# Performance work log

Measured on AMD Instinct MI355X. Metric: run time of the kernel, lower is better.

Reference implementation:

```python
import math
import jax
import jax.numpy as jnp
from jax import lax
import numpy as np

D_MODEL = 1024
BATCH = 4
SEQ = 8192
DEPTH = 2

GRID_W = 64
HEAD_DIM = 64
N_BRANCH = 4
BRANCH_W = 256
Q_BLOCK = 128
ROPE_THETA = 10000.0
EPS = 1e-6
NEG_INF = -1e30

MLA_HEADS = 4
MLA_Q_LORA = 256
MLA_KV_LORA = 128
MLA_NOPE = 64
MLA_ROPE = 32
MLA_V = 64

GQA_HEADS = 4
GQA_KV_HEADS = 2

DIL_PATTERNS = ((128, 1), (512, 4), (2048, 16))
DIL_GROUPS = 3
DIL_HEADS = 4

WIN_HEADS = 4
WIN_KV_HEADS = 2
WIN_HALF = 128
WIN_BLOCK = 128

T5_BUCKETS = 32
T5_MAX_DIST = 1024
T5_HEADS = DIL_GROUPS * DIL_HEADS + WIN_HEADS

IN_WIDTHS = (
    MLA_Q_LORA, MLA_KV_LORA, MLA_ROPE,
    GQA_HEADS * HEAD_DIM, GQA_KV_HEADS * HEAD_DIM, GQA_KV_HEADS * HEAD_DIM,
    DIL_GROUPS * DIL_HEADS * HEAD_DIM, DIL_GROUPS * DIL_HEADS * HEAD_DIM, DIL_GROUPS * DIL_HEADS * HEAD_DIM,
    WIN_HEADS * HEAD_DIM, WIN_KV_HEADS * HEAD_DIM, WIN_KV_HEADS * HEAD_DIM,
    N_BRANCH * BRANCH_W,
    N_BRANCH * D_MODEL,
)
IN_WIDTH = sum(IN_WIDTHS)


def rms_norm(x, g):
    xf = x.astype(jnp.float32)
    y = xf * lax.rsqrt(jnp.mean(xf * xf, axis=-1, keepdims=True) + EPS)
    return (y * g.astype(jnp.float32)).astype(x.dtype)


def rope_angles(pos, dim):
    inv = ROPE_THETA ** (-jnp.arange(0, dim, 2, dtype=jnp.float32) / dim)
    return pos.astype(jnp.float32)[:, None] * inv[None, :]


def apply_rope(x, ang):
    half = x.shape[-1] // 2
    xf = x.astype(jnp.float32)
    cos = jnp.cos(ang)[None, :, None, :]
    sin = jnp.sin(ang)[None, :, None, :]
    x1, x2 = xf[..., :half], xf[..., half:]
    return jnp.concatenate([x1 * cos - x2 * sin, x1 * sin + x2 * cos], axis=-1).astype(x.dtype)


def axial_rope(x, ang_row, ang_col):
    half = x.shape[-1] // 2
    return jnp.concatenate([apply_rope(x[..., :half], ang_row), apply_rope(x[..., half:], ang_col)], axis=-1)


def t5_bucket(rel):
    nb = T5_BUCKETS // 2
    max_exact = nb // 2
    n = jnp.abs(rel)
    nf = jnp.maximum(n, 1).astype(jnp.float32)
    large = max_exact + (jnp.log(nf / max_exact) / math.log(T5_MAX_DIST / max_exact)
                         * (nb - max_exact)).astype(jnp.int32)
    large = jnp.minimum(large, nb - 1)
    return jnp.where(rel > 0, nb, 0) + jnp.where(n < max_exact, n, large)


def band_t5_bias(table, block, stride, head_lo, hk, g):
    offs = jnp.arange(3 * block)[None, :] - block - jnp.arange(block)[:, None]
    bias = table[t5_bucket(offs * stride)][..., head_lo:head_lo + hk * g]
    return jnp.transpose(bias, (2, 0, 1)).reshape(hk, g, block, 3 * block).astype(jnp.float32)


def dense_attention(q, k, v):
    b, s, hk, g, d = q.shape
    scale = d ** -0.5
    nblk = s // Q_BLOCK
    qb = jnp.moveaxis(q.reshape(b, nblk, Q_BLOCK, hk, g, d), 1, 0)

    def attend(q_blk):
        logits = jnp.einsum("bqkgd,bskd->bkgqs", q_blk, k).astype(jnp.float32) * scale
        p = jax.nn.softmax(logits, axis=-1).astype(v.dtype)
        return jnp.einsum("bkgqs,bskd->bqkgd", p, v)

    out = lax.map(attend, qb)
    return jnp.moveaxis(out, 0, 1).reshape(b, s, hk, g, v.shape[-1])


def banded_attention(q, k, v, half_window, block, bias, sink):
    b, L, hk, g, d = q.shape
    dv = v.shape[-1]
    scale = d ** -0.5
    nblk = -(-L // block)
    lp = nblk * block
    pad = lp - L
    qp = jnp.pad(q, ((0, 0), (0, pad), (0, 0), (0, 0), (0, 0)))
    kp = jnp.pad(k, ((0, 0), (block, block + pad), (0, 0), (0, 0)))
    vp = jnp.pad(v, ((0, 0), (block, block + pad), (0, 0), (0, 0)))
    valid = jnp.pad(jnp.ones((L,), dtype=bool), (block, block + pad)).reshape(nblk + 2, block)
    kb = kp.reshape(b, nblk + 2, block, hk, d)
    vb = vp.reshape(b, nblk + 2, block, hk, dv)
    kband = jnp.concatenate([kb[:, :-2], kb[:, 1:-1], kb[:, 2:]], axis=2)
    vband = jnp.concatenate([vb[:, :-2], vb[:, 1:-1], vb[:, 2:]], axis=2)
    kvalid = jnp.concatenate([valid[:-2], valid[1:-1], valid[2:]], axis=1)
    offs = jnp.arange(3 * block)[None, :] - block - jnp.arange(block)[:, None]
    mask = (jnp.abs(offs) <= half_window)[None, :, :] & kvalid[:, None, :]
    qb = qp.reshape(b, nblk, block, hk, g, d)
    logits = jnp.einsum("bnqkgd,bnskd->bnkgqs", qb, kband).astype(jnp.float32) * scale + bias
    logits = jnp.where(mask[None, :, None, None], logits, NEG_INF)
    m = jnp.max(logits, axis=-1, keepdims=True)
    if sink is not None:
        sk = sink.astype(jnp.float32)[None, None, :, :, None, None]
        m = jnp.maximum(m, sk)
        e = jnp.exp(logits - m)
        ssum = jnp.sum(e, axis=-1, keepdims=True) + jnp.exp(sk - m)
    else:
        e = jnp.exp(logits - m)
        ssum = jnp.sum(e, axis=-1, keepdims=True)
    p = (e / ssum).astype(v.dtype)
    out = jnp.einsum("bnkgqs,bnskd->bnqkgd", p, vband).reshape(b, lp, hk, g, dv)[:, :L]
    lse = (m + jnp.log(ssum))[..., 0]
    lse = jnp.transpose(lse, (0, 1, 4, 2, 3)).reshape(b, lp, hk, g)[:, :L]
    return out, lse


def dilated_group(q, k, v, dilation, half_steps, bias):
    b, s, h, d = q.shape
    L = s // dilation

    def to_sub(t):
        return t.reshape(b, L, dilation, h, d).transpose(0, 2, 1, 3, 4).reshape(b * dilation, L, h, d)

    out, lse = banded_attention(to_sub(q)[:, :, :, None, :], to_sub(k), to_sub(v),
                                half_steps, half_steps, bias, None)
    out = out[:, :, :, 0].reshape(b, dilation, L, h, d).transpose(0, 2, 1, 3, 4).reshape(b, s, h, d)
    lse = lse[..., 0].reshape(b, dilation, L, h).transpose(0, 2, 1, 3).reshape(b, s, h)
    return out, lse


def setup_inputs(seed: int = 0) -> dict:
    key = jax.random.key(seed)
    ks = jax.random.split(key, 16)
    f32 = jnp.float32

    def nrm(k, shape, scale):
        return jax.random.normal(k, shape, f32) * scale

    def gain(k, shape):
        return 1.0 + 0.05 * jax.random.normal(k, shape, f32)

    return {
        "x": nrm(ks[0], (BATCH, SEQ, D_MODEL), 1.0),
        "norm_g": gain(ks[1], (DEPTH, D_MODEL)),
        "w_in": nrm(ks[2], (DEPTH, D_MODEL, IN_WIDTH), D_MODEL ** -0.5),
        "mla_q_norm_g": gain(ks[3], (DEPTH, MLA_Q_LORA)),
        "mla_kv_norm_g": gain(ks[4], (DEPTH, MLA_KV_LORA)),
        "w_mla_q_up": nrm(ks[5], (DEPTH, MLA_Q_LORA, MLA_HEADS * (MLA_NOPE + MLA_ROPE)), MLA_Q_LORA ** -0.5),
        "w_mla_kv_up": nrm(ks[6], (DEPTH, MLA_KV_LORA, MLA_HEADS * (MLA_NOPE + MLA_V)), MLA_KV_LORA ** -0.5),
        "gqa_q_norm_g": gain(ks[7], (DEPTH, HEAD_DIM)),
        "gqa_k_norm_g": gain(ks[8], (DEPTH, HEAD_DIM)),
        "win_sink": nrm(ks[9], (DEPTH, WIN_HEADS), 0.5),
        "t5_table": nrm(ks[10], (T5_BUCKETS, T5_HEADS), 0.2),
        "w_branch": nrm(ks[11], (DEPTH, N_BRANCH, BRANCH_W, D_MODEL), BRANCH_W ** -0.5),
        "w_out": nrm(ks[12], (DEPTH, D_MODEL, D_MODEL), D_MODEL ** -0.5),
        "final_norm_g": gain(ks[13], (D_MODEL,)),
    }


def reference(x, norm_g, w_in, mla_q_norm_g, mla_kv_norm_g, w_mla_q_up, w_mla_kv_up,
              gqa_q_norm_g, gqa_k_norm_g, win_sink, t5_table, w_branch, w_out, final_norm_g):
    b, s, _ = x.shape
    rows = s // GRID_W
    pos = jnp.arange(s, dtype=jnp.int32)
    row_idx = jnp.repeat(jnp.arange(rows, dtype=jnp.int32), GRID_W)
    col_idx = jnp.tile(jnp.arange(GRID_W, dtype=jnp.int32), rows)
    ang_1d = rope_angles(pos, MLA_ROPE)
    ang_row = rope_angles(row_idx, HEAD_DIM // 2)
    ang_col = rope_angles(col_idx, HEAD_DIM // 2)

    dil_bias = [band_t5_bias(t5_table, w // (2 * r), r, gi * DIL_HEADS, DIL_HEADS, 1)
                for gi, (w, r) in enumerate(DIL_PATTERNS)]
    g_win = WIN_HEADS // WIN_KV_HEADS
    win_bias = band_t5_bias(t5_table, WIN_BLOCK, 1, DIL_GROUPS * DIL_HEADS, WIN_KV_HEADS, g_win)
    split_at = np.cumsum(IN_WIDTHS)[:-1].tolist()
    g_gqa = GQA_HEADS // GQA_KV_HEADS

    for l in range(DEPTH):
        xn = rms_norm(x, norm_g[l])
        proj = xn @ w_in[l]
        (a_q, a_kv, a_kr, b_q, b_k, b_v, c_q, c_k, c_v,
         d_q, d_k, d_v, gate_path, merge_logits) = jnp.split(proj, split_at, axis=-1)

        cq = rms_norm(a_q, mla_q_norm_g[l])
        qa = (cq @ w_mla_q_up[l]).reshape(b, s, MLA_HEADS, MLA_NOPE + MLA_ROPE)
        q_a = jnp.concatenate([qa[..., :MLA_NOPE], apply_rope(qa[..., MLA_NOPE:], ang_1d)], axis=-1)
        ckv = rms_norm(a_kv, mla_kv_norm_g[l])
        kv = (ckv @ w_mla_kv_up[l]).reshape(b, s, MLA_HEADS, MLA_NOPE + MLA_V)
        k_rope = apply_rope(a_kr[:, :, None, :], ang_1d)
        k_a = jnp.concatenate([kv[..., :MLA_NOPE],
                               jnp.broadcast_to(k_rope, (b, s, MLA_HEADS, MLA_ROPE))], axis=-1)
        y_a = dense_attention(q_a[:, :, :, None, :], k_a, kv[..., MLA_NOPE:]).reshape(b, s, MLA_HEADS * MLA_V)

        q_b = axial_rope(rms_norm(b_q.reshape(b, s, GQA_HEADS, HEAD_DIM), gqa_q_norm_g[l]), ang_row, ang_col)
        k_b = axial_rope(rms_norm(b_k.reshape(b, s, GQA_KV_HEADS, HEAD_DIM), gqa_k_norm_g[l]), ang_row, ang_col)
        y_b = dense_attention(q_b.reshape(b, s, GQA_KV_HEADS, g_gqa, HEAD_DIM), k_b,
                              b_v.reshape(b, s, GQA_KV_HEADS, HEAD_DIM)).reshape(b, s, GQA_HEADS * HEAD_DIM)

        cq5 = c_q.reshape(b, s, DIL_GROUPS, DIL_HEADS, HEAD_DIM)
        ck5 = c_k.reshape(b, s, DIL_GROUPS, DIL_HEADS, HEAD_DIM)
        cv5 = c_v.reshape(b, s, DIL_GROUPS, DIL_HEADS, HEAD_DIM)
        outs, lses = [], []
        for gi, (w, r) in enumerate(DIL_PATTERNS):
            o, lse = dilated_group(cq5[:, :, gi], ck5[:, :, gi], cv5[:, :, gi], r, w // (2 * r), dil_bias[gi])
            outs.append(o)
            lses.append(lse)
        alpha = jax.nn.softmax(jnp.stack(lses, axis=0), axis=0)
        y_c = jnp.sum(alpha[..., None] * jnp.stack(outs, axis=0).astype(jnp.float32), axis=0)
        y_c = y_c.astype(x.dtype).reshape(b, s, DIL_HEADS * HEAD_DIM)

        y_d, _ = banded_attention(d_q.reshape(b, s, WIN_KV_HEADS, g_win, HEAD_DIM),
                                  d_k.reshape(b, s, WIN_KV_HEADS, HEAD_DIM),
                                  d_v.reshape(b, s, WIN_KV_HEADS, HEAD_DIM),
                                  WIN_HALF, WIN_BLOCK, win_bias,
                                  win_sink[l].reshape(WIN_KV_HEADS, g_win))
        y_d = y_d.reshape(b, s, WIN_HEADS * HEAD_DIM)

        y = jnp.concatenate([y_a, y_b, y_c, y_d], axis=-1) * jax.nn.silu(gate_path)
        branch = jnp.einsum("bsnc,ncd->bsnd", y.reshape(b, s, N_BRANCH, BRANCH_W), w_branch[l])
        gates = jax.nn.sigmoid(merge_logits.reshape(b, s, N_BRANCH, D_MODEL))
        x = x + jnp.sum(gates * branch, axis=2) @ w_out[l]

    return rms_norm(x, final_norm_g)
```

## Files before the change

kernel.hip:

```cpp
#include <hip/hip_runtime.h>
#include <hip/hip_cooperative_groups.h>
#include <cstdio>
namespace cg = cooperative_groups;

typedef unsigned short bf16_t;
using bf16x8 = __attribute__((ext_vector_type(8))) short;
using f32x4 = __attribute__((ext_vector_type(4))) float;
using u32x4 = __attribute__((ext_vector_type(4))) unsigned;
using f32x16 = __attribute__((ext_vector_type(16))) float;
using bf16x4 = __attribute__((ext_vector_type(4))) short;
#define DI __device__ __forceinline__

constexpr int SEQ = 8192;
constexpr int PW = 4864;
constexpr int C_BQ = 0, C_BK = 256, C_BV = 384, C_CQ = 512, C_CK = 1280, C_CV = 2048, C_DQ = 2816, C_DK = 3072,
              C_DV = 3200, C_GATE = 3328, C_AQ = 4352, C_AKV = 4608, C_AKR = 4736;
constexpr int C_MERGED = 512;

struct Params {
  const float* x; const float* norm_g; const float* w_in; const float* q_norm_g; const float* kv_norm_g;
  const float* w_q_up; const float* w_kv_up; const float* gq_g; const float* gk_g; const float* sink;
  const float* t5; const float* w_branch; const float* w_out; const float* final_g;
  float* out; char* ws;
};
// ... 150 lines not shown
DI void norm_rows_f32(float* io, const float* __restrict__ g, int item) {
  const int lane = otid() & 63, wid = otid() >> 6;
  for (int i = 0; i < 8; ++i) {
    size_t row = (size_t)item * 32 + wid * 8 + i;
    float4* s = (float4*)(io + row * 1024);
    float4 v[4]; float ss = 0.f;
#pragma unroll
    for (int j = 0; j < 4; ++j) { v[j] = s[lane + 64 * j]; ss += v[j].x * v[j].x + v[j].y * v[j].y + v[j].z * v[j].z + v[j].w * v[j].w; }
    ss = wave_sum(ss);
    float sc = rsqrtf(ss * (1.0f / 1024.0f) + 1e-6f);
#pragma unroll
    for (int j = 0; j < 4; ++j) {
      float4 gg = ((const float4*)g)[lane + 64 * j];
      float4 o; o.x = v[j].x * sc * gg.x; o.y = v[j].y * sc * gg.y; o.z = v[j].z * sc * gg.z; o.w = v[j].w * sc * gg.w;
      s[lane + 64 * j] = o;
    }
  }
}

constexpr int LLD = 72;
constexpr int GST = 128 * 64;
template <int NT, bool LOWREG = false>
DI void gemm_mainloop(f32x4 (&acc)[4][NT], const bf16_t* A, int lda, const bf16_t* Bt, int ldb, int K, bf16_t* sA, bf16_t* sB, int bstride = 32) {
  constexpr int NB = NT;
  const int tid = otid(), lane = tid & 63, wid = tid >> 6;
  const int wm = wid >> 1, wn = wid & 1, fr = lane & 15, fq = lane >> 4;
  u32x4 ra[4], rb[NB];
  const int nk = K >> 6;
  const bf16_t* ap = A + (size_t)(tid >> 3) * lda + (tid & 7) * 8;
  const bf16_t* bp = Bt + (size_t)(tid >> 3) * ldb + (tid & 7) * 8;
  const int so = (tid >> 3) * 64 + (((tid & 7) ^ ((tid >> 4) & 7)) * 8);
  const int fsw = fr >> 1;
#define GLOAD(ko) do { \
    _Pragma("unroll") for (int i = 0; i < 4; ++i) ra[i] = *(const u32x4*)(ap + (size_t)(32 * i) * lda + (ko)); \
    _Pragma("unroll") for (int i = 0; i < NB; ++i) rb[i] = *(const u32x4*)(bp + (size_t)(bstride * i) * ldb + (ko)); } while (0)
#define GSTORE(st) do { \
    _Pragma("unroll") for (int i = 0; i < 4; ++i) *(u32x4*)(sA + (st) * GST + so + 32 * i * 64) = ra[i]; \
    _Pragma("unroll") for (int i = 0; i < NB; ++i) *(u32x4*)(sB + (st) * GST + so + 32 * i * 64) = rb[i]; } while (0)
#define GCOMPUTE(st) do { \
    const bf16_t* cA = sA + (st) * GST; const bf16_t* cB = sB + (st) * GST; \
    _Pragma("unroll") for (int ks = 0; ks < 2; ++ks) { \
      bf16x8 af[4], bfr[NT]; \
      _Pragma("unroll") for (int mi = 0; mi < 4; ++mi) af[mi] = *(const bf16x8*)(cA + (wm * 64 + mi * 16 + fr) * 64 + (((ks * 4 + fq) ^ fsw) * 8)); \
      _Pragma("unroll") for (int ni = 0; ni < NT; ++ni) bfr[ni] = *(const bf16x8*)(cB + (wn * NT * 16 + ni * 16 + fr) * 64 + (((ks * 4 + fq) ^ fsw) * 8)); \
      _Pragma("unroll") for (int mi = 0; mi < 4; ++mi) \
        _Pragma("unroll") for (int ni = 0; ni < NT; ++ni) acc[mi][ni] = __builtin_amdgcn_mfma_f32_16x16x32_bf16(bfr[ni], af[mi], acc[mi][ni], 0, 0, 0); \
    } } while (0)
  __syncthreads();
  GLOAD(0); GSTORE(0);
  if (nk > 1) GLOAD(64);
  __syncthreads();
  for (int kt = 0; kt < nk; ++kt) {
    const int cur = kt & 1;
    if (kt + 1 < nk) { GSTORE(cur ^ 1); if (kt + 2 < nk) GLOAD((kt + 2) * 64); }
    if (LOWREG) {
      const bf16_t* cA = sA + cur * GST; const bf16_t* cB = sB + cur * GST;
#pragma nounroll
      for (int ks = 0; ks < 2; ++ks) {
        bf16x8 af[4], bfr[NT];
#pragma unroll
        for (int mi = 0; mi < 4; ++mi) af[mi] = *(const bf16x8*)(cA + (wm * 64 + mi * 16 + fr) * 64 + (((ks * 4 + fq) ^ fsw) * 8));
#pragma unroll
        for (int ni = 0; ni < NT; ++ni) bfr[ni] = *(const bf16x8*)(cB + (wn * NT * 16 + ni * 16 + fr) * 64 + (((ks * 4 + fq) ^ fsw) * 8));
#pragma unroll
        for (int mi = 0; mi < 4; ++mi)
#pragma unroll
          for (int ni = 0; ni < NT; ++ni) acc[mi][ni] = __builtin_amdgcn_mfma_f32_16x16x32_bf16(bfr[ni], af[mi], acc[mi][ni], 0, 0, 0);
      }
    } else GCOMPUTE(cur);
    __syncthreads();
  }
#undef GLOAD
#undef GSTORE
#undef GCOMPUTE
}
template <int NT>
DI void zero_acc(f32x4 (&acc)[4][NT]) {
#pragma unroll
  for (int mi = 0; mi < 4; ++mi)
#pragma unroll
    for (int ni = 0; ni < NT; ++ni) acc[mi][ni] = f32x4{0.f, 0.f, 0.f, 0.f};
}

DI void inproj_tile(const Params& p, int l, int tile, char* smem) {
  bf16_t* sA = (bf16_t*)smem; bf16_t* sB = sA + 2 * GST;
  const int mt = tile & 255, nt = tile >> 8;
  f32x4 acc[4][4]; zero_acc<4>(acc);
  gemm_mainloop<4>(acc, P_XN + (size_t)mt * 128 * 1024, 1024, P_W1T + ((size_t)l * 4864 + nt * 128) * 1024, 1024, 1024, sA, sB);
  const int lane = otid() & 63, wid = otid() >> 6, wm = wid >> 1, wn = wid & 1, fr = lane & 15, fq = lane >> 4;
#pragma unroll
  for (int mi = 0; mi < 4; ++mi)
#pragma unroll
    for (int ni = 0; ni < 4; ++ni) {
      size_t row = (size_t)mt * 128 + wm * 64 + mi * 16 + fr; int col = nt * 128 + wn * 64 + ni * 16 + fq * 4;
      uint2 o; o.x = pack2(acc[mi][ni][0], acc[mi][ni][1]); o.y = pack2(acc[mi][ni][2], acc[mi][ni][3]);
      *(uint2*)(P_PROJ + row * PW + col) = o;
    }
}

DI void row_scales(const bf16_t* A, int lda, int K, float* sRow) {
  const int row = otid() >> 1, half = otid() & 1;
  const int per = K >> 1;
  const bf16_t* a = A + (size_t)row * lda + half * per;
  float ss = 0.f;
  for (int c = 0; c < per; c += 8) {
    uint4 u = *(const uint4*)(a + c);
    float f;
    f = BLO(u.x); ss += f * f; f = BHI(u.x); ss += f * f; f = BLO(u.y); ss += f * f; f = BHI(u.y); ss += f * f;
    f = BLO(u.z); ss += f * f; f = BHI(u.z); ss += f * f; f = BLO(u.w); ss += f * f; f = BHI(u.w); ss += f * f;
  }
  ss += __shfl_xor(ss, 1);
  if (half == 0) sRow[row] = rsqrtf(ss / (float)K + 1e-6f);
}
DI void mla_item(const Params& p, int l, int item, char* smem) {
  bf16_t* sA = (bf16_t*)smem; bf16_t* sB = sA + 2 * GST; float* sRow = (float*)(sB + 2 * GST);
  const int lane = otid() & 63, wid = otid() >> 6, wm = wid >> 1, wn = wid & 1, fr = lane & 15, fq = lane >> 4;
  if (item < 768) {
    const int mt = item & 255, nt = item >> 8;
    const bf16_t* A = P_PROJ + (size_t)mt * 128 * PW + C_AQ;
    __syncthreads();
    row_scales(A, PW, 256, sRow);
    f32x4 acc[4][4]; zero_acc<4>(acc);
    gemm_mainloop<4>(acc, A, PW, P_WQT + ((size_t)l * 384 + nt * 128) * 256, 256, 256, sA, sB);
    if (nt < 2) {
#pragma unroll
      for (int mi = 0; mi < 4; ++mi)
#pragma unroll
        for (int ni = 0; ni < 4; ++ni) {
          int rl = wm * 64 + mi * 16 + fr; size_t t = (size_t)mt * 128 + rl; float s = sRow[rl] * QS96;
          int c = nt * 128 + wn * 64 + ni * 16 + fq * 4; int h = c >> 6, d = c & 63;
          uint2 o; o.x = pack2(acc[mi][ni][0] * s, acc[mi][ni][1] * s); o.y = pack2(acc[mi][ni][2] * s, acc[mi][ni][3] * s);
          *(uint2*)(P_QA + t * 384 + h * 96 + d) = o;
        }
    } else {
#pragma unroll
      for (int mi = 0; mi < 4; ++mi)
#pragma unroll
        for (int np = 0; np < 2; ++np) {
          int rl = wm * 64 + mi * 16 + fr; size_t t = (size_t)mt * 128 + rl; float s = sRow[rl] * QS96;
          int pos = (int)(t & (SEQ - 1)); int h = wn * 2 + np;
          const float* cs = P_ROPE + pos * 32 + fq * 4;
          float o1[4], o2[4];
#pragma unroll
          for (int j = 0; j < 4; ++j) {
            float x1 = acc[mi][np * 2][j] * s, x2 = acc[mi][np * 2 + 1][j] * s; float c = cs[j], sn = cs[16 + j];
            o1[j] = x1 * c - x2 * sn; o2[j] = x1 * sn + x2 * c;
          }
          uint2 a; a.x = pack2(o1[0], o1[1]); a.y = pack2(o1[2], o1[3]);
          uint2 b; b.x = pack2(o2[0], o2[1]); b.y = pack2(o2[2], o2[3]);
          *(uint2*)(P_QA + t * 384 + h * 96 + 64 + fq * 4) = a;
          *(uint2*)(P_QA + t * 384 + h * 96 + 80 + fq * 4) = b;
        }
    }
  } else if (item < 768 + 1024) {
    const int it = item - 768; const int mt = it & 255, h = it >> 8;
    const bf16_t* A = P_PROJ + (size_t)mt * 128 * PW + C_AKV;
    __syncthreads();
    row_scales(A, PW, 128, sRow);
    f32x4 acc[4][4]; zero_acc<4>(acc);
    gemm_mainloop<4>(acc, A, PW, P_WKVT + ((size_t)l * 512 + h * 128) * 128, 128, 128, sA, sB);
#pragma unroll
    for (int mi = 0; mi < 4; ++mi)
#pragma unroll
      for (int ni = 0; ni < 4; ++ni) {
        int rl = wm * 64 + mi * 16 + fr; size_t t = (size_t)mt * 128 + rl; float s = sRow[rl];
        int d = ni * 16 + fq * 4;
        uint2 o; o.x = pack2(acc[mi][ni][0] * s, acc[mi][ni][1] * s); o.y = pack2(acc[mi][ni][2] * s, acc[mi][ni][3] * s);
        if (wn == 0) *(uint2*)(P_KA + t * 384 + h * 96 + d) = o;
        else *(uint2*)(P_VA + t * 256 + h * 64 + d) = o;
      }
  } else {
    const int it = item - 1792;
    const int half = lane >> 5, pl = lane & 31;
    for (int i = 0; i < 32; ++i) {
      size_t t = (size_t)it * 128 + wid * 32 + i; int pos = (int)(t & (SEQ - 1));
      bf16_t* row = P_PROJ + t * PW;
#pragma unroll
// ... 241 lines not shown
    seen = seen || has;
    float ls = 0.f;
#pragma unroll
    for (int i = 0; i < 16; ++i) { p0[i] = __builtin_amdgcn_exp2f(p0[i]); p1[i] = __builtin_amdgcn_exp2f(p1[i]); ls += p0[i] + p1[i]; }
    l_run += ls;
    bf16x8 pb0 = pack8(p0, 0), pb1 = pack8(p0, 8), pb2 = pack8(p1, 0), pb3 = pack8(p1, 8);
    const unsigned vb = vb0 + cur * VBYTES;
    pv_block<0, VLD>(o0, vb, pb0, pb1, pb2, pb3);
    pv_block<1, VLD>(o1, vb, pb0, pb1, pb2, pb3);
    if (j + 1 < hi) BSTORE(cur ^ 1);
    __syncthreads();
  }
#undef BLOAD
#undef BSTORE
  const float ltot = half_swap_sum(l_run);
  const float inv = 1.0f / ltot;
  bf16_t* orow = outp + (size_t)qi * ldo;
  if (!SINK && h == 0) lse_out[(size_t)qi * ldl] = m_run + __log2f(ltot);
#pragma unroll
  for (int db = 0; db < 2; ++db)
#pragma unroll
    for (int g4 = 0; g4 < 4; ++g4) {
      bf16_t* gp = orow + 32 * db + 8 * g4 + 4 * h;
      float y[4];
      if (SINK) {
        uint2 u = *(const uint2*)gp;
        float g[4] = {BLO(u.x), BHI(u.x), BLO(u.y), BHI(u.y)};
#pragma unroll
        for (int e = 0; e < 4; ++e) { float ov = db == 0 ? o0[4 * g4 + e] : o1[4 * g4 + e]; y[e] = ov * inv * g[e] / (1.0f + __expf(-g[e])); }
      } else {
#pragma unroll
        for (int e = 0; e < 4; ++e) { float ov = db == 0 ? o0[4 * g4 + e] : o1[4 * g4 + e]; y[e] = ov * inv; }
      }
      uint2 w; w.x = pack2(y[0], y[1]); w.y = pack2(y[2], y[3]);
      *(uint2*)gp = w;
    }
}
DI void band_item(const Params& p, int l, int idx, char* smem) {
  if (idx < 3072) {
    const int g = idx >> 10, rem = idx & 1023, h = rem & 3, rem2 = rem >> 2, b = rem2 >> 6, u = rem2 & 63;
    const int sh = 2 * g, rr = 1 << sh;
    const int rho = u & (rr - 1), qblk = u >> sh;
    const size_t tok0 = (size_t)b * SEQ + rho;
    bf16_t* base = P_PROJ + tok0 * PW + g * 256 + h * 64;
    attn_band_mfma<64, false>(base + C_CQ, (size_t)rr * PW, base + C_CK, base + C_CV, (size_t)rr * PW, SEQ >> sh, qblk * 128,
                              P_LUTC + (g * 4 + h) * 129, 0.f, base + C_CQ, (size_t)rr * PW, P_LSE + tok0 * 12 + g * 4 + h, (size_t)rr * 12, smem);
  } else {
    const int it = idx - 3072, hq = it & 3, rem = it >> 2, b = rem >> 6, qblk = rem & 63;
    bf16_t* base = P_PROJ + (size_t)b * SEQ * PW;
    attn_band_mfma<128, true>(base + C_DQ + hq * 64, PW, base + C_DK + (hq >> 1) * 64, base + C_DV + (hq >> 1) * 64, PW, SEQ, qblk * 128,
                              P_LUTD + hq * 257, p.sink[l * 4 + hq] * LOG2E, base + C_GATE + 768 + hq * 64, PW, nullptr, 0, smem);
  }
}
DI void combine_c(const Params& p) {
  for (size_t u = (size_t)blockIdx.x * 256 + otid(); u < (size_t)32768 * 32; u += (size_t)gridDim.x * 256) {
    const size_t t = u >> 5; const int h = (int)(u >> 3) & 3, ch = (int)u & 7;
    const float* ls = P_LSE + t * 12 + h;
    float l0 = ls[0], l1 = ls[4], l2 = ls[8];
    float mx = fmaxf(l0, fmaxf(l1, l2));
    float a0 = __builtin_amdgcn_exp2f(l0 - mx), a1 = __builtin_amdgcn_exp2f(l1 - mx), a2 = __builtin_amdgcn_exp2f(l2 - mx);
    float inv = 1.0f / (a0 + a1 + a2); a0 *= inv; a1 *= inv; a2 *= inv;
    const bf16_t* row = P_PROJ + t * PW;
    uint4 x0 = *(const uint4*)(row + C_CQ + h * 64 + ch * 8), x1 = *(const uint4*)(row + C_CQ + 256 + h * 64 + ch * 8),
          x2 = *(const uint4*)(row + C_CQ + 512 + h * 64 + ch * 8);
    bf16_t* gp = P_PROJ + t * PW + C_GATE + 512 + h * 64 + ch * 8;
    uint4 gu = *(const uint4*)gp;
    unsigned xa[4] = {x0.x, x0.y, x0.z, x0.w}, xb[4] = {x1.x, x1.y, x1.z, x1.w}, xc[4] = {x2.x, x2.y, x2.z, x2.w}, gg[4] = {gu.x, gu.y, gu.z, gu.w};
    unsigned ov[4];
#pragma unroll
    for (int e = 0; e < 4; ++e) {
      float ylo = a0 * BLO(xa[e]) + a1 * BLO(xb[e]) + a2 * BLO(xc[e]);
      float yhi = a0 * BHI(xa[e]) + a1 * BHI(xb[e]) + a2 * BHI(xc[e]);
      float glo = BLO(gg[e]), ghi = BHI(gg[e]);
      ov[e] = pack2(ylo * glo / (1.0f + __expf(-glo)), yhi * ghi / (1.0f + __expf(-ghi)));
    }
    uint4 w; w.x = ov[0]; w.y = ov[1]; w.z = ov[2]; w.w = ov[3];
    *(uint4*)gp = w;
  }
}

DI void merge_tile(const Params& p, int l, int tile, char* smem) {
  bf16_t* sA = (bf16_t*)smem; bf16_t* sB = sA + 2 * GST;
  const int mt = tile & 255, nt = tile >> 8;
  f32x4 accM[4][4]; zero_acc<4>(accM);
#pragma unroll 1
  for (int n = 0; n < 4; ++n) {
    unsigned sg[4][4][2];
    {
      f32x4 accG[4][4]; zero_acc<4>(accG);
      gemm_mainloop<4>(accG, P_XN + (size_t)mt * 128 * 1024, 1024, P_WMT + ((size_t)l * 4096 + n * 1024 + nt * 128) * 1024, 1024, 1024, sA, sB);
#pragma unroll
      for (int mi = 0; mi < 4; ++mi)
#pragma unroll
        for (int ni = 0; ni < 4; ++ni) {
          float s0 = 1.0f / (1.0f + __expf(-accG[mi][ni][0])), s1 = 1.0f / (1.0f + __expf(-accG[mi][ni][1]));
          float s2 = 1.0f / (1.0f + __expf(-accG[mi][ni][2])), s3 = 1.0f / (1.0f + __expf(-accG[mi][ni][3]));
          sg[mi][ni][0] = pack2(s0, s1); sg[mi][ni][1] = pack2(s2, s3);
        }
    }
#pragma unroll
    for (int half = 0; half < 2; ++half) {
      f32x4 accB[4][2]; zero_acc<2>(accB);
      gemm_mainloop<2>(accB, P_PROJ + (size_t)mt * 128 * PW + C_GATE + n * 256, PW,
                       P_WBT + ((size_t)(l * 4 + n) * 1024 + nt * 128 + half * 32) * 256, 256, 256, sA, sB, 64);
#pragma unroll
      for (int mi = 0; mi < 4; ++mi)
#pragma unroll
        for (int ni = 0; ni < 2; ++ni) {
          const int nn = half * 2 + ni;
          accM[mi][nn][0] += accB[mi][ni][0] * BLO(sg[mi][nn][0]); accM[mi][nn][1] += accB[mi][ni][1] * BHI(sg[mi][nn][0]);
          accM[mi][nn][2] += accB[mi][ni][2] * BLO(sg[mi][nn][1]); accM[mi][nn][3] += accB[mi][ni][3] * BHI(sg[mi][nn][1]);
        }
    }
  }
  const int lane = otid() & 63, wid = otid() >> 6, wm = wid >> 1, wn = wid & 1, fr = lane & 15, fq = lane >> 4;
#pragma unroll
  for (int mi = 0; mi < 4; ++mi)
#pragma unroll
    for (int ni = 0; ni < 4; ++ni) {
      size_t row = (size_t)mt * 128 + wm * 64 + mi * 16 + fr; int col = nt * 128 + wn * 64 + ni * 16 + fq * 4;
      uint2 o; o.x = pack2(accM[mi][ni][0], accM[mi][ni][1]); o.y = pack2(accM[mi][ni][2], accM[mi][ni][3]);
      *(uint2*)(P_PROJ + row * PW + C_MERGED + col) = o;
    }
}

DI void outproj_tile(const Params& p, int l, int tile, char* smem) {
  bf16_t* sA = (bf16_t*)smem; bf16_t* sB = sA + 2 * GST;
  const int mt = tile & 255, nt = tile >> 8;
  f32x4 acc[4][4]; zero_acc<4>(acc);
  gemm_mainloop<4>(acc, P_PROJ + (size_t)mt * 128 * PW + C_MERGED, PW, P_WOT + ((size_t)l * 1024 + nt * 128) * 1024, 1024, 1024, sA, sB);
  const float* xin = l == 0 ? p.x : p.out;
  const int lane = otid() & 63, wid = otid() >> 6, wm = wid >> 1, wn = wid & 1, fr = lane & 15, fq = lane >> 4;
#pragma unroll
  for (int mi = 0; mi < 4; ++mi)
#pragma unroll
    for (int ni = 0; ni < 4; ++ni) {
      size_t row = (size_t)mt * 128 + wm * 64 + mi * 16 + fr; int col = nt * 128 + wn * 64 + ni * 16 + fq * 4;
      float4 xi = *(const float4*)(xin + row * 1024 + col);
      float4 o; o.x = xi.x + acc[mi][ni][0]; o.y = xi.y + acc[mi][ni][1]; o.z = xi.z + acc[mi][ni][2]; o.w = xi.w + acc[mi][ni][3];
      *(float4*)(p.out + row * 1024 + col) = o;
    }
}


#define XB_TMO      128
#define XB_XCNT(j)  (256  + 64 * (j))
#define XB_XSUB(j)  (1280 + 64 * (j))
#define XB_XGEN(j)  (2304 + 64 * (j))
#define XB_TOP      3328
#define XB_TOPGEN   3392
#define XCD_BAR_WORDS 3456
#define XB_SPIN_CAP (1u << 18)
#define LAS __attribute__((address_space(3)))
DI unsigned xb_ld(unsigned* p)              { return __hip_atomic_load(p, __ATOMIC_RELAXED, __HIP_MEMORY_SCOPE_AGENT); }
DI unsigned xb_add(unsigned* p, unsigned v) { return __hip_atomic_fetch_add(p, v, __ATOMIC_RELAXED, __HIP_MEMORY_SCOPE_AGENT); }
DI unsigned xb_xcc_id() { return (unsigned)__builtin_amdgcn_s_getreg((3 << 11) | 20) & 0xFu; }
#define XB_SPIN(cond, bar) do { unsigned _sp = 0; while (cond) { __builtin_amdgcn_s_sleep(1); \
    if ((++_sp & 255u) == 0u) { if (xb_ld(&(bar)[XB_TMO])) break; if (_sp > XB_SPIN_CAP) { atomicAdd(&(bar)[XB_TMO], 1u); break; } } } } while (0)
struct XcdBarrier { unsigned* bar; unsigned x; volatile LAS unsigned* st; };
DI XcdBarrier xcd_barrier_post(unsigned* bar, volatile LAS unsigned* st) {
  XcdBarrier b; b.bar = bar; b.x = xb_xcc_id(); b.st = st;
  if (threadIdx.x == 0) (void)xb_add(&bar[XB_XCNT(b.x)], 1u);
  return b;
}
DI void xcd_barrier_complete(unsigned* bar, unsigned x, unsigned& nloc, unsigned& nx) {
  const unsigned G = gridDim.x * gridDim.y * gridDim.z;
  unsigned sum, cnt, mine, sp = 0u;
  for (;;) {
    sum = 0u; cnt = 0u; mine = 0u;
#pragma unroll
    for (unsigned j = 0; j < 16; ++j) { const unsigned c = xb_ld(&bar[XB_XCNT(j)]); sum += c; cnt += (c > 0u) ? 1u : 0u; mine = (j == x) ? c : mine; }
    if (sum == G) break;
    __builtin_amdgcn_s_sleep(1);
    if ((++sp & 255u) == 0u) { if (xb_ld(&bar[XB_TMO])) break; if (sp > XB_SPIN_CAP) { atomicAdd(&bar[XB_TMO], 1u); break; } }
  }
  nloc = mine > 0u ? mine : 1u; nx = cnt > 0u ? cnt : 1u;
}
DI void xcd_barrier(const XcdBarrier& b) {
  asm volatile("s_waitcnt vmcnt(0)" ::: "memory");
  __syncthreads();
  if (threadIdx.x == 0) {
    unsigned* bar = b.bar;
    __builtin_amdgcn_s_waitcnt(0);
    unsigned nloc = b.st[0], nx = b.st[1];
    if (nloc == 0u) { xcd_barrier_complete(bar, b.x, nloc, nx); b.st[0] = nloc; b.st[1] = nx; }
    const unsigned old = xb_add(&bar[XB_XSUB(b.x)], 1u);
    const unsigned gen = old / nloc;
    if (old + 1u == (gen + 1u) * nloc) {
      __builtin_amdgcn_fence(__ATOMIC_RELEASE, "agent");
      asm volatile("s_waitcnt vmcnt(0)" ::: "memory");
      const unsigned og = xb_add(&bar[XB_TOP], 1u);
      const unsigned tg = og / nx;
      if (og + 1u == (tg + 1u) * nx) xb_add(&bar[XB_TOPGEN], 1u);
      else XB_SPIN(xb_ld(&bar[XB_TOPGEN]) == tg, bar);
      __builtin_amdgcn_fence(__ATOMIC_ACQUIRE, "agent");
      xb_add(&bar[XB_XGEN(b.x)], 1u);
      asm volatile("s_waitcnt vmcnt(0)" ::: "memory");
    } else {
      XB_SPIN(xb_ld(&bar[XB_XGEN(b.x)]) == gen, bar);
      __builtin_amdgcn_fence(__ATOMIC_ACQUIRE, "agent");
      asm volatile("s_waitcnt vmcnt(0)" ::: "memory");
    }
  }
  __syncthreads();
}

DI void run_phase(const Params& p, int ph, char* smem, bool never) {
  const int G = gridDim.x, B = blockIdx.x;
  if (ph == 0) {
    for (int i = B; i < 6097; i += G) prep_item(p, i, (float*)smem);
    for (int i = B; i < 1024; i += G) norm_rows_bf16(p.x, p.norm_g, P_XN, i);
  } else if (ph == 14) {
    for (int i = B; i < 1024; i += G) norm_rows_f32(p.out, p.final_g, i);
  } else if (ph == 7) {
    for (int i = B; i < 1024; i += G) norm_rows_bf16(p.out, p.norm_g + 1024, P_XN, i);
  } else {
    const int l = ph > 7 ? 1 : 0; const int s = ph > 7 ? ph - 8 : ph - 1;
    const int xcd = B & 7, lb = B >> 3, nl = G >> 3;
    if (s == 0) {
      for (int w = lb; w < 64 * 19; w += nl) {
        const int it = w >> 6, l64 = w & 63;
        int mt, nt;
        if (it < 16) { const int a = it >> 2, gn = it & 3; mt = 8 * (xcd + 8 * a) + (l64 & 7); nt = 8 * gn + (l64 >> 3); }
        else { const int q = (it - 16) * 64 + l64; const int ml = q / 6; mt = 8 * (xcd + 8 * (ml >> 3)) + (ml & 7); nt = 32 + q % 6; }
        inproj_tile(p, l, nt * 256 + mt, smem);
      }
    }
    else if (s == 1) { for (int i = B; i < 2048; i += G) mla_item(p, l, i, smem); }
    else if (s == 2) {
#ifdef REP_DENSE
      for (int w = lb; w < 256; w += nl) dense_item(p, l, xcd + 8 * (w >> 6), w & 63, smem, never);
#endif
      for (int w = lb; w < 256; w += nl) dense_item(p, l, xcd + 8 * (w >> 6), w & 63, smem, true);
      for (int i = B; i < 4096; i += G) band_item(p, l, i, smem);
    }
    else if (s == 3) { combine_c(p); }
    else if (s == 4) {
      for (int w = lb; w < 64 * 4; w += nl) {
        const int a = w >> 6, l64 = w & 63;
        const int mt = 8 * (xcd + 8 * a) + (l64 & 7), nt = l64 >> 3;
        merge_tile(p, l, nt * 256 + mt, smem);
      }
    }
    else {
      for (int w = lb; w < 64 * 4; w += nl) {
        const int a = w >> 6, l64 = w & 63;
        const int mt = 8 * (xcd + 8 * a) + (l64 & 7), nt = l64 >> 3;
        outproj_tile(p, l, nt * 256 + mt, smem);
      }
    }
  }
}

__global__ void __launch_bounds__(256, 2) mega(Params p, int ph_lo, int ph_hi) {
  __shared__ __attribute__((aligned(16))) char smem[66048];
  __shared__ uint4 xb_words;
  cg::grid_group grid = cg::this_grid();
  if (threadIdx.x == 0) xb_words = make_uint4(0u, 0u, 0u, 0u);
  __syncthreads();
  XcdBarrier xb = xcd_barrier_post((unsigned*)(p.ws + OFF_BAR), (volatile LAS unsigned*)&xb_words);
  if (ph_hi == 12345) grid.sync();
  for (int ph = ph_lo; ph < ph_hi; ++ph) {
    run_phase(p, ph, smem, ph_hi == 12345);
    if (ph + 1 < ph_hi) xcd_barrier(xb);
  }
}

extern "C" void kernel_launch(void* const* d_in, const int* in_sizes, int n_in, void* d_out, int out_size, void* d_ws,
                              size_t ws_size, hipStream_t stream) {
  Params p{};
  p.x = (const float*)d_in[0]; p.norm_g = (const float*)d_in[1]; p.w_in = (const float*)d_in[2];
  p.q_norm_g = (const float*)d_in[3]; p.kv_norm_g = (const float*)d_in[4]; p.w_q_up = (const float*)d_in[5];
  p.w_kv_up = (const float*)d_in[6]; p.gq_g = (const float*)d_in[7]; p.gk_g = (const float*)d_in[8];
  p.sink = (const float*)d_in[9]; p.t5 = (const float*)d_in[10]; p.w_branch = (const float*)d_in[11];
  p.w_out = (const float*)d_in[12]; p.final_g = (const float*)d_in[13];
  p.out = (float*)d_out;
  p.ws = (char*)d_ws;
  if (WS_NEED > ws_size) { fprintf(stderr, "workspace too small: need %zu have %zu\n", (size_t)WS_NEED, ws_size); return; }

  static int grid_blocks = 0;
  if (!grid_blocks) {
    int dev = 0, cus = 0, per_cu = 0;
    hipGetDevice(&dev);
    hipDeviceGetAttribute(&cus, hipDeviceAttributeMultiprocessorCount, dev);
    hipOccupancyMaxActiveBlocksPerMultiprocessor(&per_cu, mega, 256, 0);
    if (per_cu < 1) per_cu = 1;
    if (per_cu > 2) per_cu = 2;
    grid_blocks = cus * per_cu;
  }
  hipMemsetAsync((char*)d_ws + OFF_BAR, 0, 16384, stream);
  int lo = 0, hi = 15;
  void* args[] = {&p, &lo, &hi};
  hipError_t e = hipLaunchCooperativeKernel((void*)mega, dim3(grid_blocks), dim3(256), args, 0, stream);
  if (e != hipSuccess) fprintf(stderr, "cooperative launch failed: %s (grid %d)\n", hipGetErrorString(e), grid_blocks);
}
```

Baseline: 4.917 ms.

## Use 128x256 GEMM tiles for projections and batch merge-gate GEMMs

Adds a 128x256 double-buffered GEMM mainloop in which each wave computes a 64x128 sub-tile. The input and output projections use it, halving the number of N-tiles and cutting re-reads of the A operand. The merge step now computes all four branches' sigmoid gates for a 64-column slice in one wide GEMM via a strided B-row gather, then runs four narrower branch GEMMs against them. Work-item mappings are updated to the new tile counts. Larger accumulators, 128 VGPRs plus the held gate values, raise register pressure and risk spills or lower occupancy.

```diff
diff --git a/kernel.hip b/kernel.hip
--- a/kernel.hip
+++ b/kernel.hip
@@ -256,17 +256,67 @@
     for (int ni = 0; ni < NT; ++ni) acc[mi][ni] = f32x4{0.f, 0.f, 0.f, 0.f};
 }
 
+
+constexpr int BGA = 128 * 32, BGB = 256 * 32;
+DI void gemm_big(f32x4 (&acc)[4][8], const bf16_t* A, int lda, const bf16_t* Bt, int ldb, int K, char* smem, int s1 = 64, int s2 = 128, int brow = -1) {
+  bf16_t* sA = (bf16_t*)smem; bf16_t* sB = sA + 2 * BGA;
+  const int tid = otid(), lane = tid & 63, wid = tid >> 6;
+  const int wm = wid >> 1, wn = wid & 1, fr = lane & 15, fq = lane >> 4;
+  const int nk = K >> 5;
+  const bf16_t* ap = A + (size_t)(tid >> 2) * lda + (tid & 3) * 8;
+  const bf16_t* bp = Bt + (size_t)(brow >= 0 ? brow : (tid >> 2)) * ldb + (tid & 3) * 8;
+  const int so = (tid >> 2) * 32 + (((tid & 3) ^ (((tid >> 5) & 1) << 1)) * 8);
+  const int fo = fr * 32 + ((fq ^ (((fr >> 3) & 1) << 1)) * 8);
+  u32x4 ra[2], rb[4];
+#define BLOADG(kt) do { \
+    _Pragma("unroll") for (int i = 0; i < 2; ++i) ra[i] = *(const u32x4*)(ap + (size_t)(64 * i) * lda + (kt) * 32); \
+    _Pragma("unroll") for (int i = 0; i < 4; ++i) rb[i] = *(const u32x4*)(bp + (size_t)((i & 1) * s1 + (i >> 1) * s2) * ldb + (kt) * 32); } while (0)
+#define BSTOREG(st) do { \
+    _Pragma("unroll") for (int i = 0; i < 2; ++i) *(u32x4*)(sA + (st) * BGA + so + 64 * i * 32) = ra[i]; \
+    _Pragma("unroll") for (int i = 0; i < 4; ++i) *(u32x4*)(sB + (st) * BGB + so + 64 * i * 32) = rb[i]; } while (0)
+  __syncthreads();
+  BLOADG(0); BSTOREG(0);
+  if (nk > 1) BLOADG(1);
+  __syncthreads();
+  for (int kt = 0; kt < nk; ++kt) {
+    const int cur = kt & 1;
+    if (kt + 1 < nk) { BSTOREG(cur ^ 1); if (kt + 2 < nk) BLOADG(kt + 2); }
+    const bf16_t* cA = sA + cur * BGA + (wm * 64) * 32 + fo; const bf16_t* cB = sB + cur * BGB + (wn * 128) * 32 + fo;
+    bf16x8 af[4];
+#pragma unroll
+    for (int mi = 0; mi < 4; ++mi) af[mi] = *(const bf16x8*)(cA + mi * 16 * 32);
+#pragma unroll
+    for (int nh = 0; nh < 2; ++nh) {
+      bf16x8 bfr[4];
+#pragma unroll
+      for (int ni = 0; ni < 4; ++ni) bfr[ni] = *(const bf16x8*)(cB + (nh * 4 + ni) * 16 * 32);
+#pragma unroll
+      for (int mi = 0; mi < 4; ++mi)
+#pragma unroll
+        for (int ni = 0; ni < 4; ++ni) acc[mi][nh * 4 + ni] = __builtin_amdgcn_mfma_f32_16x16x32_bf16(bfr[ni], af[mi], acc[mi][nh * 4 + ni], 0, 0, 0);
+    }
+    __syncthreads();
+  }
+#undef BLOADG
+#undef BSTOREG
+}
+DI void zero_acc8(f32x4 (&acc)[4][8]) {
+#pragma unroll
+  for (int mi = 0; mi < 4; ++mi)
+#pragma unroll
+    for (int ni = 0; ni < 8; ++ni) acc[mi][ni] = f32x4{0.f, 0.f, 0.f, 0.f};
+}
+
 DI void inproj_tile(const Params& p, int l, int tile, char* smem) {
-  bf16_t* sA = (bf16_t*)smem; bf16_t* sB = sA + 2 * GST;
   const int mt = tile & 255, nt = tile >> 8;
-  f32x4 acc[4][4]; zero_acc<4>(acc);
-  gemm_mainloop<4>(acc, P_XN + (size_t)mt * 128 * 1024, 1024, P_W1T + ((size_t)l * 4864 + nt * 128) * 1024, 1024, 1024, sA, sB);
+  f32x4 acc[4][8]; zero_acc8(acc);
+  gemm_big(acc, P_XN + (size_t)mt * 128 * 1024, 1024, P_W1T + ((size_t)l * 4864 + nt * 256) * 1024, 1024, 1024, smem);
   const int lane = otid() & 63, wid = otid() >> 6, wm = wid >> 1, wn = wid & 1, fr = lane & 15, fq = lane >> 4;
 #pragma unroll
   for (int mi = 0; mi < 4; ++mi)
 #pragma unroll
-    for (int ni = 0; ni < 4; ++ni) {
-      size_t row = (size_t)mt * 128 + wm * 64 + mi * 16 + fr; int col = nt * 128 + wn * 64 + ni * 16 + fq * 4;
+    for (int ni = 0; ni < 8; ++ni) {
+      size_t row = (size_t)mt * 128 + wm * 64 + mi * 16 + fr; int col = nt * 256 + wn * 128 + ni * 16 + fq * 4;
       uint2 o; o.x = pack2(acc[mi][ni][0], acc[mi][ni][1]); o.y = pack2(acc[mi][ni][2], acc[mi][ni][3]);
       *(uint2*)(P_PROJ + row * PW + col) = o;
     }
@@ -674,60 +724,59 @@
 DI void merge_tile(const Params& p, int l, int tile, char* smem) {
   bf16_t* sA = (bf16_t*)smem; bf16_t* sB = sA + 2 * GST;
   const int mt = tile & 255, nt = tile >> 8;
-  f32x4 accM[4][4]; zero_acc<4>(accM);
+  unsigned sg[4][8][2];
+  {
+    f32x4 accG[4][8]; zero_acc8(accG);
+    gemm_big(accG, P_XN + (size_t)mt * 128 * 1024, 1024, P_WMT + ((size_t)l * 4096 + nt * 64) * 1024, 1024, 1024, smem, 2048, 32,
+             (otid() >> 7) * 1024 + ((otid() >> 2) & 31));
+#pragma unroll
+    for (int mi = 0; mi < 4; ++mi)
+#pragma unroll
+      for (int ni = 0; ni < 8; ++ni) {
+        float s0 = 1.0f / (1.0f + __expf(-accG[mi][ni][0])), s1 = 1.0f / (1.0f + __expf(-accG[mi][ni][1]));
+        float s2 = 1.0f / (1.0f + __expf(-accG[mi][ni][2])), s3 = 1.0f / (1.0f + __expf(-accG[mi][ni][3]));
+        sg[mi][ni][0] = pack2(s0, s1); sg[mi][ni][1] = pack2(s2, s3);
+      }
+  }
+  f32x4 accM[4][2]; zero_acc<2>(accM);
 #pragma unroll 1
   for (int n = 0; n < 4; ++n) {
-    unsigned sg[4][4][2];
-    {
-      f32x4 accG[4][4]; zero_acc<4>(accG);
-      gemm_mainloop<4>(accG, P_XN + (size_t)mt * 128 * 1024, 1024, P_WMT + ((size_t)l * 4096 + n * 1024 + nt * 128) * 1024, 1024, 1024, sA, sB);
-#pragma unroll
-      for (int mi = 0; mi < 4; ++mi)
-#pragma unroll
-        for (int ni = 0; ni < 4; ++ni) {
-          float s0 = 1.0f / (1.0f + __expf(-accG[mi][ni][0])), s1 = 1.0f / (1.0f + __expf(-accG[mi][ni][1]));
-          float s2 = 1.0f / (1.0f + __expf(-accG[mi][ni][2])), s3 = 1.0f / (1.0f + __expf(-accG[mi][ni][3]));
-          sg[mi][ni][0] = pack2(s0, s1); sg[mi][ni][1] = pack2(s2, s3);
-        }
-    }
-#pragma unroll
-    for (int half = 0; half < 2; ++half) {
-      f32x4 accB[4][2]; zero_acc<2>(accB);
-      gemm_mainloop<2>(accB, P_PROJ + (size_t)mt * 128 * PW + C_GATE + n * 256, PW,
-                       P_WBT + ((size_t)(l * 4 + n) * 1024 + nt * 128 + half * 32) * 256, 256, 256, sA, sB, 64);
-#pragma unroll
-      for (int mi = 0; mi < 4; ++mi)
-#pragma unroll
-        for (int ni = 0; ni < 2; ++ni) {
-          const int nn = half * 2 + ni;
-          accM[mi][nn][0] += accB[mi][ni][0] * BLO(sg[mi][nn][0]); accM[mi][nn][1] += accB[mi][ni][1] * BHI(sg[mi][nn][0]);
-          accM[mi][nn][2] += accB[mi][ni][2] * BLO(sg[mi][nn][1]); accM[mi][nn][3] += accB[mi][ni][3] * BHI(sg[mi][nn][1]);
-        }
-    }
+    f32x4 accB[4][2]; zero_acc<2>(accB);
+    gemm_mainloop<2>(accB, P_PROJ + (size_t)mt * 128 * PW + C_GATE + n * 256, PW, P_WBT + ((size_t)(l * 4 + n) * 1024 + nt * 64) * 256, 256, 256, sA, sB);
+#pragma unroll
+    for (int mi = 0; mi < 4; ++mi)
+#pragma unroll
+      for (int ni = 0; ni < 2; ++ni) {
+        accM[mi][ni][0] += accB[mi][ni][0] * BLO(sg[mi][ni][0]); accM[mi][ni][1] += accB[mi][ni][1] * BHI(sg[mi][ni][0]);
+        accM[mi][ni][2] += accB[mi][ni][2] * BLO(sg[mi][ni][1]); accM[mi][ni][3] += accB[mi][ni][3] * BHI(sg[mi][ni][1]);
+      }
+#pragma unroll
+    for (int mi = 0; mi < 4; ++mi)
+#pragma unroll
+      for (int k = 0; k < 6; ++k) { sg[mi][k][0] = sg[mi][k + 2][0]; sg[mi][k][1] = sg[mi][k + 2][1]; }
   }
   const int lane = otid() & 63, wid = otid() >> 6, wm = wid >> 1, wn = wid & 1, fr = lane & 15, fq = lane >> 4;
 #pragma unroll
   for (int mi = 0; mi < 4; ++mi)
 #pragma unroll
-    for (int ni = 0; ni < 4; ++ni) {
-      size_t row = (size_t)mt * 128 + wm * 64 + mi * 16 + fr; int col = nt * 128 + wn * 64 + ni * 16 + fq * 4;
+    for (int ni = 0; ni < 2; ++ni) {
+      size_t row = (size_t)mt * 128 + wm * 64 + mi * 16 + fr; int col = nt * 64 + wn * 32 + ni * 16 + fq * 4;
       uint2 o; o.x = pack2(accM[mi][ni][0], accM[mi][ni][1]); o.y = pack2(accM[mi][ni][2], accM[mi][ni][3]);
       *(uint2*)(P_PROJ + row * PW + C_MERGED + col) = o;
     }
 }
 
 DI void outproj_tile(const Params& p, int l, int tile, char* smem) {
-  bf16_t* sA = (bf16_t*)smem; bf16_t* sB = sA + 2 * GST;
   const int mt = tile & 255, nt = tile >> 8;
-  f32x4 acc[4][4]; zero_acc<4>(acc);
-  gemm_mainloop<4>(acc, P_PROJ + (size_t)mt * 128 * PW + C_MERGED, PW, P_WOT + ((size_t)l * 1024 + nt * 128) * 1024, 1024, 1024, sA, sB);
+  f32x4 acc[4][8]; zero_acc8(acc);
+  gemm_big(acc, P_PROJ + (size_t)mt * 128 * PW + C_MERGED, PW, P_WOT + ((size_t)l * 1024 + nt * 256) * 1024, 1024, 1024, smem);
   const float* xin = l == 0 ? p.x : p.out;
   const int lane = otid() & 63, wid = otid() >> 6, wm = wid >> 1, wn = wid & 1, fr = lane & 15, fq = lane >> 4;
 #pragma unroll
   for (int mi = 0; mi < 4; ++mi)
 #pragma unroll
-    for (int ni = 0; ni < 4; ++ni) {
-      size_t row = (size_t)mt * 128 + wm * 64 + mi * 16 + fr; int col = nt * 128 + wn * 64 + ni * 16 + fq * 4;
+    for (int ni = 0; ni < 8; ++ni) {
+      size_t row = (size_t)mt * 128 + wm * 64 + mi * 16 + fr; int col = nt * 256 + wn * 128 + ni * 16 + fq * 4;
       float4 xi = *(const float4*)(xin + row * 1024 + col);
       float4 o; o.x = xi.x + acc[mi][ni][0]; o.y = xi.y + acc[mi][ni][1]; o.z = xi.z + acc[mi][ni][2]; o.w = xi.w + acc[mi][ni][3];
       *(float4*)(p.out + row * 1024 + col) = o;
@@ -810,11 +859,11 @@
     const int l = ph > 7 ? 1 : 0; const int s = ph > 7 ? ph - 8 : ph - 1;
     const int xcd = B & 7, lb = B >> 3, nl = G >> 3;
     if (s == 0) {
-      for (int w = lb; w < 64 * 19; w += nl) {
+      for (int w = lb; w < 64 * 8 + 96; w += nl) {
         const int it = w >> 6, l64 = w & 63;
         int mt, nt;
-        if (it < 16) { const int a = it >> 2, gn = it & 3; mt = 8 * (xcd + 8 * a) + (l64 & 7); nt = 8 * gn + (l64 >> 3); }
-        else { const int q = (it - 16) * 64 + l64; const int ml = q / 6; mt = 8 * (xcd + 8 * (ml >> 3)) + (ml & 7); nt = 32 + q % 6; }
+        if (it < 8) { const int a = it >> 1, gn = it & 1; mt = 8 * (xcd + 8 * a) + (l64 & 7); nt = 8 * gn + (l64 >> 3); }
+        else { const int q = (it - 8) * 64 + l64; const int ml = q / 3; mt = 8 * (xcd + 8 * (ml >> 3)) + (ml & 7); nt = 16 + q % 3; }
         inproj_tile(p, l, nt * 256 + mt, smem);
       }
     }
@@ -828,16 +877,16 @@
     }
     else if (s == 3) { combine_c(p); }
     else if (s == 4) {
-      for (int w = lb; w < 64 * 4; w += nl) {
-        const int a = w >> 6, l64 = w & 63;
-        const int mt = 8 * (xcd + 8 * a) + (l64 & 7), nt = l64 >> 3;
+      for (int w = lb; w < 64 * 8; w += nl) {
+        const int it = w >> 6, l64 = w & 63, a = it >> 1, gn = it & 1;
+        const int mt = 8 * (xcd + 8 * a) + (l64 & 7), nt = 8 * gn + (l64 >> 3);
         merge_tile(p, l, nt * 256 + mt, smem);
       }
     }
     else {
-      for (int w = lb; w < 64 * 4; w += nl) {
+      for (int w = lb; w < 64 * 2; w += nl) {
         const int a = w >> 6, l64 = w & 63;
-        const int mt = 8 * (xcd + 8 * a) + (l64 & 7), nt = l64 >> 3;
+        const int mt = 8 * (xcd + 8 * (2 * a + (l64 >> 5))) + (l64 & 7), nt = (l64 >> 3) & 3;
         outproj_tile(p, l, nt * 256 + mt, smem);
       }
     }
```

Result: faster. 4.713 ms (-4.2%).
